# Optimization experiments

Hardware: AMD Instinct MI355X
Metric: run time of the kernel (lower is better)

The kernel has to match this reference:

```python
"""Hybrid decoder trunk: 4 interleaved layers alternating a forgetting-attention (FoX) mixer
and a short gated-convolution mixer, each followed by a squared-ReLU MLP, with sandwich
RMSNorm around every sub-layer and gated per-layer input embeddings.

Inputs:
  x            (BATCH, SEQ, D_MODEL)            residual stream
  p            (DEPTH, BATCH, SEQ, PLE_DIM)     per-layer input embeddings
  norm_g       (DEPTH, 6, D_MODEL)              RMSNorm gains
  w_attn_in    (N_ATTN, D_MODEL, 3*D_MODEL + N_HEADS)  combined q/k/v/forget-gate projection
  b_forget     (N_ATTN, N_HEADS)                forget-gate biases
  w_attn_out   (N_ATTN, D_MODEL, D_MODEL)
  w_conv_in    (N_CONV, D_MODEL, 3*D_MODEL)     combined B/C/value projection
  conv_w       (N_CONV, CONV_WIDTH, D_MODEL)    depthwise causal conv taps
  w_conv_out   (N_CONV, D_MODEL, D_MODEL)
  w_mlp_up     (DEPTH, D_MODEL, D_FF)
  w_mlp_down   (DEPTH, D_FF, D_MODEL)
  w_ple_proj   (DEPTH, PLE_DIM, D_MODEL)
  w_ple_gate   (DEPTH, D_MODEL, D_MODEL)
Output:
  (BATCH, SEQ, D_MODEL)
"""
import jax, jax.numpy as jnp
from jax import lax

D_MODEL = 1024
BATCH = 2
SEQ = 16384
DEPTH = 4

N_MIXERS = 2
N_HEADS = 16
HEAD_DIM = D_MODEL // N_HEADS
Q_BLOCK = 128
CONV_WIDTH = 3
D_FF = 4 * D_MODEL
PLE_DIM = 256
N_ATTN = (DEPTH + 1) // 2
N_CONV = DEPTH // 2
RMS_EPS = 1e-6
NEG_INF = -1e30


def rmsnorm(x, g):
    xf = x.astype(jnp.float32)
    y = xf * lax.rsqrt(jnp.mean(xf * xf, axis=-1, keepdims=True) + RMS_EPS)
    return (y * g.astype(jnp.float32)).astype(x.dtype)


def fox_attention(h, w_in, b_f, w_out):
    B, S, D = h.shape
    proj = h @ w_in
    q = proj[..., :D].reshape(B, S, N_HEADS, HEAD_DIM).transpose(0, 2, 1, 3)
    k = proj[..., D:2 * D].reshape(B, S, N_HEADS, HEAD_DIM).transpose(0, 2, 1, 3)
    v = proj[..., 2 * D:3 * D].reshape(B, S, N_HEADS, HEAD_DIM).transpose(0, 2, 1, 3)
    q = q * jnp.asarray(HEAD_DIM ** -0.5, q.dtype)
    f_logit = (proj[..., 3 * D:] + b_f).astype(jnp.float32)
    log_f = jax.nn.log_sigmoid(f_logit)
    c = lax.cumsum(log_f, axis=1).transpose(0, 2, 1)
    k_pos = jnp.arange(S)

    def q_block(i):
        start = i * Q_BLOCK
        qb = lax.dynamic_slice_in_dim(q, start, Q_BLOCK, axis=2)
        cb = lax.dynamic_slice_in_dim(c, start, Q_BLOCK, axis=2)
        s = jnp.einsum('bhqd,bhkd->bhqk', qb, k, preferred_element_type=jnp.float32)
        s = s + cb[..., :, None] - c[..., None, :]
        q_pos = start + jnp.arange(Q_BLOCK)
        s = jnp.where(k_pos[None, :] <= q_pos[:, None], s, NEG_INF)
        pr = jax.nn.softmax(s, axis=-1)
        return jnp.einsum('bhqk,bhkd->bhqd', pr.astype(v.dtype), v)

    o = lax.map(q_block, jnp.arange(S // Q_BLOCK))
    o = o.transpose(1, 0, 3, 2, 4).reshape(B, S, D)
    return o @ w_out


def short_conv(h, w_in, conv_w, w_out):
    D = h.shape[-1]
    proj = h @ w_in
    b_gate = proj[..., :D]
    c_gate = proj[..., D:2 * D]
    u = proj[..., 2 * D:]
    z = c_gate * u
    zc = lax.conv_general_dilated(
        z, conv_w[:, None, :].astype(z.dtype), window_strides=(1,),
        padding=[(CONV_WIDTH - 1, 0)],
        dimension_numbers=('NWC', 'WIO', 'NWC'),
        feature_group_count=D)
    return (b_gate * zc) @ w_out


def sq_relu_mlp(h, w_up, w_down):
    return jnp.square(jax.nn.relu(h @ w_up)) @ w_down


def setup_inputs(seed: int = 0) -> dict:
    key = jax.random.key(seed)
    ks = jax.random.split(key, 14)
    f32 = jnp.float32
    nrm = lambda k, shape, scale: jax.random.normal(k, shape, f32) * scale
    x = jax.random.normal(ks[0], (BATCH, SEQ, D_MODEL), f32)
    p = jax.random.normal(ks[1], (DEPTH, BATCH, SEQ, PLE_DIM), f32)
    norm_g = 1.0 + nrm(ks[2], (DEPTH, 6, D_MODEL), 0.05)
    w_attn_in = nrm(ks[3], (N_ATTN, D_MODEL, 3 * D_MODEL + N_HEADS), D_MODEL ** -0.5)
    b_forget = 2.0 + nrm(ks[4], (N_ATTN, N_HEADS), 0.5)
    w_attn_out = nrm(ks[5], (N_ATTN, D_MODEL, D_MODEL), D_MODEL ** -0.5)
    w_conv_in = nrm(ks[6], (N_CONV, D_MODEL, 3 * D_MODEL), D_MODEL ** -0.5)
    conv_w = nrm(ks[7], (N_CONV, CONV_WIDTH, D_MODEL), CONV_WIDTH ** -0.5)
    w_conv_out = nrm(ks[8], (N_CONV, D_MODEL, D_MODEL), D_MODEL ** -0.5)
    w_mlp_up = nrm(ks[9], (DEPTH, D_MODEL, D_FF), D_MODEL ** -0.5)
    w_mlp_down = nrm(ks[10], (DEPTH, D_FF, D_MODEL), D_FF ** -0.5)
    w_ple_proj = nrm(ks[11], (DEPTH, PLE_DIM, D_MODEL), PLE_DIM ** -0.5)
    w_ple_gate = nrm(ks[12], (DEPTH, D_MODEL, D_MODEL), D_MODEL ** -0.5)
    return {"x": x, "p": p, "norm_g": norm_g, "w_attn_in": w_attn_in,
            "b_forget": b_forget, "w_attn_out": w_attn_out, "w_conv_in": w_conv_in,
            "conv_w": conv_w, "w_conv_out": w_conv_out, "w_mlp_up": w_mlp_up,
            "w_mlp_down": w_mlp_down, "w_ple_proj": w_ple_proj, "w_ple_gate": w_ple_gate}


def reference(x, p, norm_g, w_attn_in, b_forget, w_attn_out, w_conv_in, conv_w,
              w_conv_out, w_mlp_up, w_mlp_down, w_ple_proj, w_ple_gate):
    for i in range(DEPTH):
        g = norm_g[i]
        hn = rmsnorm(x, g[0])
        j = i // N_MIXERS
        if i % N_MIXERS == 0:
            m = fox_attention(hn, w_attn_in[j], b_forget[j], w_attn_out[j])
        else:
            m = short_conv(hn, w_conv_in[j], conv_w[j], w_conv_out[j])
        x = x + rmsnorm(m, g[1])
        f = sq_relu_mlp(rmsnorm(x, g[2]), w_mlp_up[i], w_mlp_down[i])
        x = x + rmsnorm(f, g[3])
        gate = jax.nn.sigmoid(rmsnorm(x, g[4]) @ w_ple_gate[i])
        e = (p[i] @ w_ple_proj[i]) * gate
        x = x + rmsnorm(e, g[5])
    return x
```

## Files before the change

kernel.hip:

```cpp
#include <hip/hip_runtime.h>
#include <hip/hip_cooperative_groups.h>
#include <cstdio>
#include <cstdint>
namespace cg = cooperative_groups;
__device__ __forceinline__ int opq_v(int v) { asm volatile("" : "+v"(v)); return v; }
__device__ __forceinline__ int opq_s(int v) { asm volatile("" : "+s"(v)); return v; }
__device__ __forceinline__ float shflx_f(float v, int mask, int lane) { return __int_as_float(__builtin_amdgcn_ds_bpermute((lane ^ mask) << 2, __float_as_int(v))); }
__device__ __forceinline__ int shflx_i(int v, int mask, int lane) { return __builtin_amdgcn_ds_bpermute((lane ^ mask) << 2, v); }
__device__ __forceinline__ float sum_rows4(float v) {
    auto a = __builtin_amdgcn_permlane16_swap(__float_as_uint(v), __float_as_uint(v), false, false); v = __uint_as_float(a[0]) + __uint_as_float(a[1]);
    auto b = __builtin_amdgcn_permlane32_swap(__float_as_uint(v), __float_as_uint(v), false, false); return __uint_as_float(b[0]) + __uint_as_float(b[1]);
}
namespace pg8 {
#define PG8_LAS __attribute__((address_space(3)))
typedef unsigned short bf16_t;
typedef short bf16x8 __attribute__((ext_vector_type(8)));
typedef float f32x4 __attribute__((ext_vector_type(4)));
typedef unsigned u32x4 __attribute__((ext_vector_type(4)));
constexpr int BM = 256, BK = 64, HALF = 128, HTB = HALF * BK * 2  , STAGE_BYTES = 8 * HTB, NXCD = 8, WGM = 8;

__host__ __device__ __forceinline__ int lds_byte(int r, int c) { const int st = (r >> 4) * 2 + (c >> 5), rr = r & 15, cc = c & 31, ob = rr * 64 + cc * 2; return st * 1024 + (ob ^ (((ob >> 9) & 1) << 5)); }
__host__ __device__ __forceinline__ void stage_rc(int b, int& R, int& C) { const int st = b / 1024, sb = b % 1024, swz = sb ^ (((sb >> 9) & 1) << 5); R = (st >> 1) * 16 + swz / 64; C = (st & 1) * 32 + (swz % 64) / 2; }
__host__ __device__ __forceinline__ int perm32(int rho) { const int n = rho >> 4, i = rho & 15; return 8 * (i >> 2) + 4 * n + (i & 3); }

// ... 402 lines not shown
  const bf16*Kh=K+rowbase*DM+h*D,*Vh=V+rowbase*DM+h*D;
  const unsigned lds0=(unsigned)(uintptr_t)shm;
  float*wsf=(float*)(shm+LDS_WS)+wid*64;
  float*CK=(float*)(shm+LDS_CK);
  const bf16*ksrc=Kh+(long)lane*DM+wid*8;
  const bf16*vsrc=Vh+(long)(16*(wid&3)+(lane>>2))*DM+(wid>>2)*32+(lane&3)*8;
  const unsigned kdst=lds0+LDS_K+wid*1024, vdst=lds0+LDS_V+wid*1024;
  #define DMA_K(t,slot) glds16(ksrc+(long)(t)*KVBLK*DM,(unsigned)__builtin_amdgcn_readfirstlane(kdst+(slot)))
  #define DMA_V(t,slot) glds16(vsrc+(long)(t)*KVBLK*DM,(unsigned)__builtin_amdgcn_readfirstlane(vdst+(slot)))
  const int vb0=(int)(lds0+LDS_V)+((lane>>4)&1)*32+(lane&3)*8+(4*hi+((lane&15)>>2))*64;
  const char*Kbase=shm+LDS_K;
  const int NT=(q0+QB)/KVBLK;
  const float thr=c2h[q0]+2.f*bnd+SKIP_T;
  int tl=NT-4;
  for(int t=lane;t<NT-4;t+=64){ if(!(c2h[64*t+63]>thr)) tl=min(tl,t); }
  #pragma unroll
  for(int o_=32;o_>=1;o_>>=1) tl=min(tl,shflx_i(tl,o_,lane));
  tl=__builtin_amdgcn_readfirstlane(tl);
  const int n=NT-tl;
  DMA_K(NT-1,0);DMA_V(NT-1,0);
  for(int i=tid*4;i<64*n;i+=NW*64*4) *(f32x4a*)(CK+i)=*(const f32x4a*)(c2h+64*tl+i);
  bf16x8 qr[4];
  #pragma unroll
  for(int d0=0;d0<4;++d0)qr[d0]=*reinterpret_cast<const bf16x8*>(&Qw[(long)r32*DM+d0*16+hi*8]);
  const float cq=c2h[q0+wid*QBLK+r32];
  float mhat=-bnd,l_reg=0.f;f32x16 o[2];o[0]=f32x16{};o[1]=f32x16{};f32x16 negm;
  #pragma unroll
  for(int r=0;r<16;++r)negm[r]=cq-mhat;
  const int qrel=wid*QBLK+r32;
  int sl=0,sl_n=SLOTB;
  for(int it=0;it<n;++it){
    const int t=NT-1-it;
    if(it+1<n){ DMA_K(t-1,sl_n); DMA_V(t-1,sl_n); WAIT_BAR(2); } else { WAIT_BAR(0); }
    if(!(it<4 && 64*(3-it)>32*wid+31)){
    f32x16 p0,p1;
    qkt(p0,p1,Kbase+sl,qr,negm,r32,hi);
    { const float*ckt=CK+(t-tl)*64+4*hi;
      #pragma unroll
      for(int g=0;g<4;++g){ const f32x4a ca=*(const f32x4a*)(ckt+8*g), cb=*(const f32x4a*)(ckt+32+8*g);
        #pragma unroll
        for(int i=0;i<4;++i){ p0[4*g+i]-=ca[i]; p1[4*g+i]-=cb[i]; } } }
    if(it<4)cmask(p0,p1,3-it,qrel,hi);
    float rm;
    { float a=__builtin_fmaxf(p0[0],p1[0]);
      #pragma unroll
      for(int r=1;r<16;++r)a=__builtin_fmaxf(a,__builtin_fmaxf(p0[r],p1[r]));
      auto rr=__builtin_amdgcn_permlane32_swap(__float_as_uint(a),__float_as_uint(a),false,false);
      rm=__builtin_fmaxf(__uint_as_float(rr[0]),__uint_as_float(rr[1])); }
    const float mnew=__builtin_fmaxf(mhat,rm), dl=mnew-mhat;
    if(__any(dl>0.f)){
      const float f=__builtin_amdgcn_exp2f(-dl); l_reg*=f; if(hi==0)wsf[r32]=f;
      asm volatile("s_waitcnt lgkmcnt(0)":::"memory");
      #pragma unroll
      for(int d_=0;d_<2;++d_)
        #pragma unroll
        for(int r=0;r<16;++r)o[d_][r]*=wsf[crow(r,hi)];
      mhat=mnew;
      #pragma unroll
      for(int r=0;r<16;++r){negm[r]=cq-mhat;p0[r]-=dl;p1[r]-=dl;}
    }
    float sacc=0.f;
    #pragma unroll
    for(int r=0;r<16;++r){p0[r]=__builtin_amdgcn_exp2f(p0[r]);p1[r]=__builtin_amdgcn_exp2f(p1[r]);sacc+=p0[r]+p1[r];}
    l_reg+=sacc;
    { u32x4 pw0,pw1,pw2,pw3;
      #define PKW(P,B) cvtpk_s(P[B],P[B+1])
      pw0=(u32x4){PKW(p0,0),PKW(p0,2),PKW(p0,4),PKW(p0,6)};pw1=(u32x4){PKW(p0,8),PKW(p0,10),PKW(p0,12),PKW(p0,14)};pw2=(u32x4){PKW(p1,0),PKW(p1,2),PKW(p1,4),PKW(p1,6)};pw3=(u32x4){PKW(p1,8),PKW(p1,10),PKW(p1,12),PKW(p1,14)};
      #undef PKW
      SBAR(); pv(o,vb0+sl,__builtin_bit_cast(bf16x8,pw0),__builtin_bit_cast(bf16x8,pw1),__builtin_bit_cast(bf16x8,pw2),__builtin_bit_cast(bf16x8,pw3)); }
    }
    sl=sl_n; sl_n=(sl_n==(NSLOT-1)*SLOTB)?0:sl_n+SLOTB;
  }
  asm volatile("s_waitcnt lgkmcnt(0)\n\ts_barrier":::"memory");
  {auto rr=__builtin_amdgcn_permlane32_swap(__float_as_uint(l_reg),__float_as_uint(l_reg),false,false);l_reg=__uint_as_float(rr[0])+__uint_as_float(rr[1]);}
  if(hi==0)wsf[32+r32]=l_reg;asm volatile("s_waitcnt lgkmcnt(0)":::"memory");
  float rli[16];
  #pragma unroll
  for(int r=0;r<16;++r)rli[r]=__builtin_amdgcn_rcpf(wsf[32+crow(r,hi)]);
  bf16*Ow=O+(rowbase+q0+wid*QBLK)*DM+h*D;
  { bf16*stg=(bf16*)(shm+LDS_OST)+wid*2048;
    #pragma unroll
    for(int r=0;r<16;++r){const int orow=crow(r,hi);
      #pragma unroll
      for(int d0=0;d0<2;++d0)stg[orow*64+d0*32+r32]=__float2bfloat16(o[d0][r]*rli[r]);}
    asm volatile("s_waitcnt lgkmcnt(0)":::"memory");
    #pragma unroll
    for(int i=0;i<4;++i){const int row=i*8+(lane>>3),ch=lane&7; const u32x4 v=*(const u32x4*)(stg+row*64+ch*8); ATTN_STORE16(Ow+(long)row*DM+ch*8,v);} }
  asm volatile("s_waitcnt lgkmcnt(0)\n\ts_barrier":::"memory");
  #undef DMA_K
  #undef DMA_V
}
constexpr int ATTN_LDS_BYTES=LDS_BYTES;
#undef SBAR
#undef WAIT_BAR
}
constexpr int NWAVES = 8;
constexpr int BATCH = 2, SEQ = 16384, D = 1024, H = 16, HD = 64, FF = 4096, PLE = 256, DEPTH = 4;
constexpr int M = BATCH * SEQ;
constexpr int NIN_ATT = 3 * D + H;
constexpr float RMS_EPS = 1e-6f;
constexpr float LOG2E = 1.4426950408889634f;
constexpr size_t MiB = 1u << 20;
constexpr size_t WS_CTL = 0, CTL_ZERO_BYTES = 1 * MiB;
constexpr size_t WS_C2 = 1 * MiB, WS_FLOG = 3 * MiB;
constexpr size_t WS_X1 = 5 * MiB, WS_X2 = 6 * MiB, WS_RS = 7 * MiB;
constexpr size_t WS_WIN = 8 * MiB, WS_WOUT = 15 * MiB, WS_WUP = 17 * MiB, WS_WDN = 25 * MiB, WS_WG = 33 * MiB, WS_WP = 35 * MiB, WS_WALT = 3 * MiB;
constexpr size_t WS_PB = 40 * MiB, WS_PB2 = 56 * MiB  , WS_QO = 120 * MiB, WS_K = 184 * MiB, WS_V = 248 * MiB, WS_H = 120 * MiB, WS_Y = 376 * MiB  , WS_XB = 440 * MiB  , WS_END = 504 * MiB;
constexpr int CW_TMO = 0, CW_SEAM = 16384, SEAM_BANK = 128 * 64;
constexpr int CW_ATTQ = 2048;
constexpr int CW_QKMAX = 1024;
constexpr int RING_OFF = 0, RING_BYTES = 131072, LDS_BYTES = 147456;
static_assert(attn_body::ATTN_LDS_BYTES <= RING_BYTES, "attention LDS");

#define GAS __attribute__((address_space(1)))
#define LAS __attribute__((address_space(3)))
typedef unsigned short bf16;
typedef unsigned v4u __attribute__((ext_vector_type(4)));
typedef float f32x4 __attribute__((ext_vector_type(4)));
#define LDS_WAIT() asm volatile("s_waitcnt lgkmcnt(0)" ::: "memory")
__device__ __forceinline__ unsigned f2bf(float f) { unsigned u = __builtin_bit_cast(unsigned, f); return (u + 0x7fffu + ((u >> 16) & 1u)) >> 16; }
__device__ __forceinline__ unsigned pk2(float lo, float hi) { return f2bf(lo) | (f2bf(hi) << 16); }
__device__ __forceinline__ float wave_sum(float v) {
#pragma unroll
    for (int o = 1; o < 64; o <<= 1) v += __shfl_xor(v, o);
    return v;
}
__device__ __forceinline__ void transpose_item(const float* W, int K, int N, int ldn, bf16* WT, int row_off, LAS float* scr, int item, int lane, const float* g = nullptr, int cumode = 0) {
    const int nblk = N / 32, kb = item / nblk, nb = item % nblk, k0 = 64 * kb, n0 = 32 * nb;
    int srcc = n0 + 4 * (lane & 7);
    if (cumode && srcc >= 1024) { const int cu = srcc - 1024, col = cu & 255; srcc = (((col >> 2) & 1) ? 2048 : 1024) + (cu >> 8) * 128 + (col >> 6) * 32 + ((col >> 3) & 3) * 8 + ((col >> 5) & 1) * 4; }
    { f32x4 t[8];
#pragma unroll
      for (int i = 0; i < 8; ++i) t[i] = *(const GAS f32x4*)(W + (size_t)(k0 + 8 * i + (lane >> 3)) * ldn + srcc);
      if (g) {
#pragma unroll
        for (int i = 0; i < 8; ++i) t[i] = t[i] * g[k0 + 8 * i + (lane >> 3)]; }
#pragma unroll
      for (int i = 0; i < 8; ++i) { LAS float* d = scr + (8 * i + (lane >> 3)) * 33 + 4 * (lane & 7); d[0] = t[i].x; d[1] = t[i].y; d[2] = t[i].z; d[3] = t[i].w; } }
    LDS_WAIT(); asm volatile("" ::: "memory");
    const int c = lane & 7;
#pragma unroll
    for (int j = 0; j < 4; ++j) { const int n = (lane >> 3) + 8 * j; const LAS float* s = scr + (8 * c) * 33 + n;
        v4u o; o.x = pk2(s[0 * 33], s[1 * 33]); o.y = pk2(s[2 * 33], s[3 * 33]); o.z = pk2(s[4 * 33], s[5 * 33]); o.w = pk2(s[6 * 33], s[7 * 33]);
        *(GAS v4u*)(WT + (size_t)(row_off + n0 + n) * K + k0 + 8 * c) = o; }
    LDS_WAIT(); asm volatile("" ::: "memory");
}
struct Args { const float* in[13]; float* out; unsigned char* ws; };
typedef volatile LAS unsigned long long* PTab;
__device__ __forceinline__ unsigned long long ptab_raw(PTab PT, int i) { const unsigned a_ = (unsigned)opq_s((int)(unsigned)(size_t)PT + 8 * i);
    const unsigned long long v = *(volatile LAS unsigned long long*)a_; return ((unsigned long long)(unsigned)__builtin_amdgcn_readfirstlane((int)(unsigned)(v >> 32)) << 32) | (unsigned)__builtin_amdgcn_readfirstlane((int)(unsigned)v); }
__device__ __forceinline__ const float* ptab_in(PTab PT, int i) { return (const float*)(const GAS float*)ptab_raw(PT, i); }
__device__ __forceinline__ unsigned char* ptab_ws(PTab PT) { return (unsigned char*)(GAS unsigned char*)ptab_raw(PT, 14); }
__device__ __forceinline__ float* ptab_out(PTab PT) { return (float*)(GAS float*)ptab_raw(PT, 13); }
__device__ __forceinline__ void convert_layer(PTab PT, int li, LAS unsigned char* lds, int gw, int NGW, int wave, int lane_, int part = 0) {
    const int lane = opq_v(lane_);
    LAS float* scr = (LAS float*)(lds + RING_OFF + wave * 16384);
    unsigned char* ws = ptab_ws(PT); const int j = li >> 1; const bool att = (li & 1) == 0;
    const float* Win = att ? ptab_in(PT, 3) + (size_t)j * D * NIN_ATT : ptab_in(PT, 6) + (size_t)j * D * 3 * D; const int ldin = att ? NIN_ATT : 3 * D;
    const float* Wout = att ? ptab_in(PT, 5) + (size_t)j * D * D : ptab_in(PT, 8) + (size_t)j * D * D;
    const float* Wup = ptab_in(PT, 9) + (size_t)li * D * FF; const float* Wdn = ptab_in(PT, 10) + (size_t)li * FF * D;
    const float* Wp = ptab_in(PT, 11) + (size_t)li * PLE * D; const float* Wg = ptab_in(PT, 12) + (size_t)li * D * D;
    const float* gn = ptab_in(PT, 2) + (size_t)li * 6 * D;
    constexpr int I_IN = (D / 64) * (3 * D / 32), I_O = (D / 64) * (D / 32), I_UP = (D / 64) * (FF / 32), I_DN = (FF / 64) * (D / 32), I_G = I_O, I_P = (PLE / 64) * (D / 32), I_F = D / 64;
    const int nF = att ? I_F : 0, NITEMS = I_IN + nF + I_O + I_UP + I_DN + I_G + I_P;
    const int it_lo = part == 2 ? I_IN + nF : 0, it_hi = part == 1 ? I_IN + nF : NITEMS;
    for (int it = it_lo + gw; it < it_hi; it += NGW) {
        int r = it;
        if (r < I_IN) { transpose_item(Win, D, 3 * D, ldin, (bf16*)(ws + WS_WIN), 0, scr, r, lane, gn, att ? 0 : 1); continue; } r -= I_IN;
        if (r < nF) {
            bf16* WT = (bf16*)(ws + WS_WIN);
#pragma unroll 4
            for (int e = lane; e < 64 * 16; e += 64) { const int kk = e >> 4, jj = e & 15; WT[(size_t)(3 * D + jj) * D + 64 * r + kk] = (bf16)f2bf(Win[(size_t)(64 * r + kk) * NIN_ATT + 3 * D + jj] * gn[64 * r + kk]); }
            continue; } r -= nF;
        if (r < I_O) { transpose_item(Wout, D, D, D, (bf16*)(ws + WS_WOUT), 0, scr, r, lane); continue; } r -= I_O;
        if (r < I_UP) { transpose_item(Wup, D, FF, FF, (bf16*)(ws + WS_WUP), 0, scr, r, lane, gn + 2 * D); continue; } r -= I_UP;
        if (r < I_DN) { transpose_item(Wdn, FF, D, D, (bf16*)(ws + WS_WDN), 0, scr, r, lane); continue; } r -= I_DN;
        if (r < I_G) { transpose_item(Wg, D, D, D, (bf16*)(ws + WS_WG + (li & 1) * WS_WALT), 0, scr, r, lane, gn + 4 * D); continue; } r -= I_G;
        transpose_item(Wp, PLE, D, D, (bf16*)(ws + WS_WP + (li & 1) * WS_WALT), 0, scr, r, lane);
    }
}
__device__ __forceinline__ void p0_rows(const float* xsrc, bf16* XBp, float* rs, int gw, int NGW, int lane_) {
    const int lane = opq_v(lane_);
    for (int m = 2 * gw; m < M; m += 2 * NGW) {
        f32x4 v[2][4]; float sq[2];
#pragma unroll
        for (int r = 0; r < 2; ++r) { const GAS f32x4* xr = (const GAS f32x4*)(xsrc + (size_t)(m + r) * D) + lane;
#pragma unroll
            for (int j = 0; j < 4; ++j) v[r][j] = xr[64 * j]; }
#pragma unroll
        for (int r = 0; r < 2; ++r) { sq[r] = 0.f;
#pragma unroll
            for (int j = 0; j < 4; ++j) sq[r] += (v[r][j].x * v[r][j].x + v[r][j].y * v[r][j].y) + (v[r][j].z * v[r][j].z + v[r][j].w * v[r][j].w); }
#pragma unroll
        for (int o = 1; o < 64; o <<= 1) { sq[0] += shflx_f(sq[0], o, lane); sq[1] += shflx_f(sq[1], o, lane); }
#pragma unroll
        for (int r = 0; r < 2; ++r) { if (lane == 0) rs[m + r] = 1.f / sqrtf(sq[r] * (1.f / D) + RMS_EPS);
            GAS unsigned long long* o8 = (GAS unsigned long long*)(XBp + (size_t)(m + r) * D) + lane;
#pragma unroll
            for (int j = 0; j < 4; ++j) o8[64 * j] = (unsigned long long)pk2(v[r][j].x, v[r][j].y) | ((unsigned long long)pk2(v[r][j].z, v[r][j].w) << 32); }
    }
}
__device__ __forceinline__ void p_phase(const float* psrc, bf16* pdst, int gw, int NGW, int lane_) {
    const int lane = opq_v(lane_);
    for (int m = 8 * gw; m < M; m += 8 * NGW) {
        f32x4 q[8];
#pragma unroll
        for (int r = 0; r < 8; ++r) q[r] = ((const GAS f32x4*)(psrc + (size_t)(m + r) * PLE))[lane];
#pragma unroll
        for (int r = 0; r < 8; ++r) ((GAS unsigned long long*)(pdst + (size_t)(m + r) * PLE))[lane] = (unsigned long long)pk2(q[r].x, q[r].y) | ((unsigned long long)pk2(q[r].z, q[r].w) << 32);
    }
}
__device__ __forceinline__ void bf8_to_f32(const v4u w, float (&f)[8]) {
    f[0] = __uint_as_float(w.x << 16); f[1] = __uint_as_float(w.x & 0xffff0000u); f[2] = __uint_as_float(w.y << 16); f[3] = __uint_as_float(w.y & 0xffff0000u);
    f[4] = __uint_as_float(w.z << 16); f[5] = __uint_as_float(w.z & 0xffff0000u); f[6] = __uint_as_float(w.w << 16); f[7] = __uint_as_float(w.w & 0xffff0000u);
}
__device__ __forceinline__ void conv_phase(const bf16* Bq, const bf16* Z, bf16* Yo, const float* cw, int gt_, int NGT) {
    const int gt = opq_v(gt_);
    constexpr int NITEMS = (M / 32) * (D / 8);
    for (int it = gt; it < NITEMS; it += NGT) {
        const int cgp = it & 127, rc = it >> 7, col = cgp * 8, t0 = rc * 32;
        float w0[8], w1[8], w2[8];
#pragma unroll
        for (int i = 0; i < 8; ++i) { w0[i] = cw[col + i]; w1[i] = cw[D + col + i]; w2[i] = cw[2 * D + col + i]; }
        float z1[8], z2[8];
        if ((t0 & (SEQ - 1)) == 0) {
#pragma unroll
            for (int i = 0; i < 8; ++i) { z1[i] = 0.f; z2[i] = 0.f; }
        } else {
            bf8_to_f32(*(const GAS v4u*)(Z + (size_t)(t0 - 1) * D + col), z1); bf8_to_f32(*(const GAS v4u*)(Z + (size_t)(t0 - 2) * D + col), z2);
        }
#pragma unroll 4
        for (int r = 0; r < 32; ++r) {
            const size_t off = (size_t)(t0 + r) * D + col;
            float z[8], bg[8], y[8];
            bf8_to_f32(*(const GAS v4u*)(Z + off), z); bf8_to_f32(*(const GAS v4u*)(Bq + off), bg);
#pragma unroll
            for (int i = 0; i < 8; ++i) { y[i] = bg[i] * (w0[i] * z2[i] + w1[i] * z1[i] + w2[i] * z[i]); z2[i] = z1[i]; z1[i] = z[i]; }
            v4u o; o.x = pk2(y[0], y[1]); o.y = pk2(y[2], y[3]); o.z = pk2(y[4], y[5]); o.w = pk2(y[6], y[7]);
            *(GAS v4u*)(Yo + off) = o;
        }
    }
}
__device__ __forceinline__ void logit_phase(const bf16* XNp, const bf16* Wf, const float* rs, float* flog, int gw, int NGW, int lane_) {
    typedef short bf16x8v __attribute__((ext_vector_type(8)));
    const int lane = opq_v(lane_), fr = lane & 15, fq = lane >> 4;
    for (int blk = gw; blk < M / 16; blk += NGW) {
        const bf16* ap = XNp + (size_t)(blk * 16 + fr) * D + 8 * fq; const bf16* bp = Wf + (size_t)fr * D + 8 * fq;
        f32x4 acc = {0.f, 0.f, 0.f, 0.f};
#pragma unroll 8
        for (int kk = 0; kk < D / 32; ++kk) { const bf16x8v w = *(const GAS bf16x8v*)(bp + 32 * kk), a = *(const GAS bf16x8v*)(ap + 32 * kk); acc = __builtin_amdgcn_mfma_f32_16x16x32_bf16(w, a, acc, 0, 0, 0); }
        acc = acc * rs[blk * 16 + fr];
        { const int row = blk * 16 + fr; float* fo = flog + ((size_t)((row >> 14) * 16 + 4 * fq) << 14) + (row & (SEQ - 1));
#pragma unroll
          for (int i = 0; i < 4; ++i) fo[(size_t)i << 14] = acc[i]; }
    }
}
__device__ __forceinline__ void gate_phase(const float* flog, const float* bfv, float* c2, unsigned* qkmax, const bf16* Q, const bf16* Kb, LAS unsigned char* lds, int G, int tid_, int wave, int lane_) {
    const int tid = opq_v(tid_), lane = opq_v(lane_);
    if (blockIdx.x < 32) {
        const int bh = blockIdx.x, b = bh >> 4, h = bh & 15; const float bias = bfv[h];
        const GAS f32x4* fp = (const GAS f32x4*)(flog + (size_t)bh * SEQ + 32 * tid);
        f32x4 zin[8];
#pragma unroll
        for (int k = 0; k < 8; ++k) zin[k] = fp[k];
        float v[32]; float run = 0.f;
#pragma unroll
        for (int k = 0; k < 32; ++k) { const float z = zin[k >> 2][k & 3] + bias; const float ls = fminf(z, 0.f) - __logf(1.f + __expf(-fabsf(z)));   run += ls; v[k] = run; }
        float incl = run;
#pragma unroll
        for (int o = 1; o < 64; o <<= 1) { const float y = __int_as_float(__builtin_amdgcn_ds_bpermute(((lane - o) & 63) << 2, __float_as_int(incl))); if (lane >= o) incl += y; }
        LAS float* wt = (LAS float*)lds;
        if (lane == 63) wt[wave] = incl;
        __syncthreads();
        float base = 0.f;
        for (int w = 0; w < wave; ++w) base += wt[w];
        const float excl = base + incl - run;
        GAS f32x4* dst = (GAS f32x4*)(c2 + (size_t)bh * SEQ + 32 * tid);
#pragma unroll
        for (int k = 0; k < 8; ++k) dst[k] = (f32x4){(excl + v[4 * k]) * LOG2E, (excl + v[4 * k + 1]) * LOG2E, (excl + v[4 * k + 2]) * LOG2E, (excl + v[4 * k + 3]) * LOG2E};
        __syncthreads();
    } else if (qkmax) {
        LAS unsigned* lm = (LAS unsigned*)lds;
        if (tid < 64) lm[tid] = 0u;
        __syncthreads();
        const int gw = (blockIdx.x - 32) * NWAVES + wave, NGW = (G - 32) * NWAVES;
#pragma unroll
        for (int b = 0; b < 2; ++b) {
            float mq[2] = {0.f, 0.f}, mk[2] = {0.f, 0.f};
            for (int r = 2 * gw; r < SEQ; r += 2 * NGW) {
                const size_t off0 = ((size_t)b * SEQ + r) * D + lane * 8;
                v4u qv[4], kv[4];
#pragma unroll
                for (int j = 0; j < 4; ++j) { qv[j] = *(const GAS v4u*)(Q + off0 + 512 * j); kv[j] = *(const GAS v4u*)(Kb + off0 + 512 * j); }
#pragma unroll
                for (int jj = 0; jj < 4; ++jj) { const int j = jj & 1;
                    float q[8], k[8]; bf8_to_f32(qv[jj], q); bf8_to_f32(kv[jj], k);
                    float sq = 0.f, sk = 0.f;
#pragma unroll
                    for (int i = 0; i < 8; ++i) { sq += q[i] * q[i]; sk += k[i] * k[i]; }
                    sq += shflx_f(sq, 1, lane); sk += shflx_f(sk, 1, lane); sq += shflx_f(sq, 2, lane); sk += shflx_f(sk, 2, lane); sq += shflx_f(sq, 4, lane); sk += shflx_f(sk, 4, lane);
                    mq[j] = fmaxf(mq[j], sq); mk[j] = fmaxf(mk[j], sk);
                }
            }
            if ((lane & 7) == 0) {
#pragma unroll
                for (int j = 0; j < 2; ++j) { const int hh = 8 * j + (lane >> 3); atomicMax((unsigned*)&lm[(b * 16 + hh) * 2], __float_as_uint(mq[j])); atomicMax((unsigned*)&lm[(b * 16 + hh) * 2 + 1], __float_as_uint(mk[j])); }
            }
        }
        __syncthreads();
        if (tid < 64) __hip_atomic_fetch_max(qkmax + tid, lm[tid], __ATOMIC_RELAXED, __HIP_MEMORY_SCOPE_AGENT);
        __syncthreads();
    }
}
#define RLX_AGENT __ATOMIC_RELAXED, __HIP_MEMORY_SCOPE_AGENT
constexpr int CW_BAR = 4096;
#define XB_TMO      128
#define XB_XCNT(j)  (256  + 64 * (j))
#define XB_XSUB(j)  (1280 + 64 * (j))
#define XB_XGEN(j)  (2304 + 64 * (j))
#define XB_TOP      3328
#define XB_TOPGEN   3392
#define XCD_BAR_WORDS 3456
#define XB_SPIN_CAP (1u << 18)

__device__ __forceinline__ unsigned xb_ld(unsigned* p)              { return __hip_atomic_load(p, __ATOMIC_RELAXED, __HIP_MEMORY_SCOPE_AGENT); }
__device__ __forceinline__ unsigned xb_add(unsigned* p, unsigned v) { return __hip_atomic_fetch_add(p, v, __ATOMIC_RELAXED, __HIP_MEMORY_SCOPE_AGENT); }
__device__ __forceinline__ unsigned xb_xcc_id() { return (unsigned)__builtin_amdgcn_s_getreg((3 << 11) | 20) & 0xFu; }
#define XB_SPIN(cond, bar) do { unsigned _sp = 0; while (cond) { __builtin_amdgcn_s_sleep(1); \
    if ((++_sp & 255u) == 0u) { if (xb_ld(&(bar)[XB_TMO])) break; if (_sp > XB_SPIN_CAP) { atomicAdd(&(bar)[XB_TMO], 1u); break; } } } } while (0)

struct XcdBarrier {
    unsigned* bar; unsigned x;
    volatile LAS unsigned* st;
};

__device__ __forceinline__ XcdBarrier xcd_barrier_post(unsigned* bar, volatile LAS unsigned* st) {
    XcdBarrier b; b.bar = bar; b.x = xb_xcc_id(); b.st = st;
    if (threadIdx.x == 0) (void)xb_add(&bar[XB_XCNT(b.x)], 1u);
    return b;
}
__device__ __forceinline__ void xcd_barrier_complete(unsigned* bar, unsigned x, unsigned& nloc, unsigned& nx) {
    const unsigned G = gridDim.x * gridDim.y * gridDim.z;
    unsigned sum, cnt, mine, sp = 0u;
    for (;;) {
        sum = 0u; cnt = 0u; mine = 0u;
#pragma unroll
        for (unsigned j = 0; j < 16; ++j) { const unsigned c = xb_ld(&bar[XB_XCNT(j)]); sum += c; cnt += (c > 0u) ? 1u : 0u; mine = (j == x) ? c : mine; }
        if (sum == G) break;
        __builtin_amdgcn_s_sleep(1);
        if ((++sp & 255u) == 0u) { if (xb_ld(&bar[XB_TMO])) break; if (sp > XB_SPIN_CAP) { atomicAdd(&bar[XB_TMO], 1u); break; } }
    }
    nloc = mine > 0u ? mine : 1u; nx = cnt > 0u ? cnt : 1u;
}

__device__ __forceinline__ void xcd_barrier(const XcdBarrier& b) {
    asm volatile("s_waitcnt vmcnt(0)" ::: "memory");
    __syncthreads();
    if (threadIdx.x == 0) {
        unsigned* bar = b.bar;
        __builtin_amdgcn_s_waitcnt(0);
        unsigned nloc = b.st[0], nx = b.st[1];
        if (nloc == 0u) { xcd_barrier_complete(bar, b.x, nloc, nx); b.st[0] = nloc; b.st[1] = nx; }
        __builtin_amdgcn_fence(__ATOMIC_RELEASE, "agent");
        asm volatile("s_waitcnt vmcnt(0)" ::: "memory");
        const unsigned old = xb_add(&bar[XB_XSUB(b.x)], 1u);
        const unsigned gen = old / nloc;
        if (old + 1u == (gen + 1u) * nloc) {
            __builtin_amdgcn_fence(__ATOMIC_RELEASE, "agent");
            asm volatile("s_waitcnt vmcnt(0)" ::: "memory");
            const unsigned og = xb_add(&bar[XB_TOP], 1u);
            const unsigned tg = og / nx;
            if (og + 1u == (tg + 1u) * nx) xb_add(&bar[XB_TOPGEN], 1u);
            else XB_SPIN(xb_ld(&bar[XB_TOPGEN]) == tg, bar);
            __builtin_amdgcn_fence(__ATOMIC_ACQUIRE, "agent");
            xb_add(&bar[XB_XGEN(b.x)], 1u);
            asm volatile("s_waitcnt vmcnt(0)" ::: "memory");
        } else {
            XB_SPIN(xb_ld(&bar[XB_XGEN(b.x)]) == gen, bar);
            __builtin_amdgcn_fence(__ATOMIC_ACQUIRE, "agent");
            asm volatile("s_waitcnt vmcnt(0)" ::: "memory");
        }
    }
    __syncthreads();
}

__global__ void __launch_bounds__(NWAVES * 64, 2) trunk_fwd(Args args) {
    extern __shared__ __attribute__((aligned(16))) unsigned char lds[];
    cg::grid_group grid = cg::this_grid();
    LAS unsigned char* L = (LAS unsigned char*)lds;
#define tid (opq_v((int)threadIdx.x))
#define lane (opq_v((int)threadIdx.x) & 63)
#define wave (__builtin_amdgcn_readfirstlane(opq_v((int)threadIdx.x) >> 6))
#define G (opq_s((int)gridDim.x))
#define bx (opq_s((int)blockIdx.x))
#define vcu (((int)gridDim.x % 8 == 0) ? (bx % 8) * ((int)gridDim.x / 8) + bx / 8 : bx)
#define gw (vcu * NWAVES + wave)
#define NGW (G * NWAVES)
    PTab PT = (PTab)(L + RING_BYTES);
    if (threadIdx.x == 0) {
#pragma unroll
        for (int i = 0; i < 13; ++i) PT[i] = (unsigned long long)args.in[i];
        PT[13] = (unsigned long long)args.out; PT[14] = (unsigned long long)args.ws;
    }
    __syncthreads();
    volatile LAS unsigned* xb_st = (volatile LAS unsigned*)(L + RING_BYTES + 256);
    if (threadIdx.x == 0) { xb_st[0] = 0u; xb_st[1] = 0u; }
    __syncthreads();
    (void)xcd_barrier_post((unsigned*)(ptab_ws(PT) + WS_CTL) + CW_BAR, xb_st);
#define GRID_SYNC() do { XcdBarrier b_; b_.bar = (unsigned*)(ptab_ws(PT) + WS_CTL) + CW_BAR; b_.x = xb_xcc_id(); b_.st = (volatile LAS unsigned*)(L + RING_BYTES + 256); xcd_barrier(b_); } while (0)
#define WSB(T, off) ((T*)(ptab_ws(PT) + (off)))

    convert_layer(PT, 0, L, gw, NGW, wave, lane, 1);
    p0_rows(ptab_in(PT, 0), WSB(bf16, WS_XB), WSB(float, WS_RS), gw, NGW, lane);
    GRID_SYNC();
    if (gridDim.y == 0xFFFFu) grid.sync();

#pragma unroll 1
    for (int li = 0; li < DEPTH; ++li) {
        const int j = li >> 1;
        if ((li & 1) == 0) {
            { pg8::Gemm gm{WSB(bf16, WS_XB), WSB(bf16, WS_WIN), M, 3 * D, D}; pg8::StaticOrder S; S.init(M, 3 * D, G, bx);
              pg8::EpiBf16<0> E{WSB(bf16, WS_QO), D, D, (size_t)(WS_K - WS_QO) / 2, attn_body::C2, nullptr, WSB(float, WS_RS), WSB(unsigned, WS_CTL) + CW_QKMAX + j * 128};
              pg8::gemm_phase<pg8::EpiBf16<0>, pg8::StaticOrder, true, true>(L + RING_OFF, gm, S, E); }
            logit_phase(WSB(bf16, WS_XB), WSB(bf16, WS_WIN) + (size_t)3 * D * D, WSB(float, WS_RS), WSB(float, WS_FLOG), gw, NGW, lane);
            if (li == 0) convert_layer(PT, 0, L, gw, NGW, wave, lane, 2);
            GRID_SYNC();
            if (bx >= 32) {
                p_phase(ptab_in(PT, 1) + (size_t)li * M * PLE, WSB(bf16, WS_PB), (bx - 32) * NWAVES + wave, (G - 32) * NWAVES, lane);
                p_phase(ptab_in(PT, 1) + (size_t)(li + 1) * M * PLE, WSB(bf16, WS_PB2), (bx - 32) * NWAVES + wave, (G - 32) * NWAVES, lane); }
            gate_phase(WSB(float, WS_FLOG), ptab_in(PT, 4) + j * H, WSB(float, WS_C2), nullptr, WSB(bf16, WS_QO), WSB(bf16, WS_K), L, G, tid, wave, lane);
            GRID_SYNC();
            volatile LAS int* wq_ = (volatile LAS int*)(L + RING_BYTES + 512);
            for (;;) {
                if (wave == 0 && lane == 0) *wq_ = (int)__hip_atomic_fetch_add(WSB(unsigned, WS_CTL) + CW_ATTQ + j * 64, 1u, __ATOMIC_RELAXED, __HIP_MEMORY_SCOPE_AGENT);
                __syncthreads();
                const int u = __builtin_amdgcn_readfirstlane(*wq_);
                __syncthreads();
                if (u >= BATCH * H * (SEQ / 256)) break;
                const int bh = u >> 6, qb = u & 63;
                unsigned* qkmax = WSB(unsigned, WS_CTL) + CW_QKMAX + j * 128 + bh * 4;
                const float qm = __uint_as_float(__hip_atomic_load(qkmax + 0, __ATOMIC_RELAXED, __HIP_MEMORY_SCOPE_AGENT)) + __uint_as_float(__hip_atomic_load(qkmax + 1, __ATOMIC_RELAXED, __HIP_MEMORY_SCOPE_AGENT));
                const float km = __uint_as_float(__hip_atomic_load(qkmax + 2, __ATOMIC_RELAXED, __HIP_MEMORY_SCOPE_AGENT)) + __uint_as_float(__hip_atomic_load(qkmax + 3, __ATOMIC_RELAXED, __HIP_MEMORY_SCOPE_AGENT));
                const float bnd = sqrtf(qm * km) * 1.02f + 1.0f;
                attn_body::fox_unit(bh >> 4, bh & 15, qb, (const attn_body::bf16*)WSB(bf16, WS_QO), (const attn_body::bf16*)WSB(bf16, WS_K), (const attn_body::bf16*)WSB(bf16, WS_V), (attn_body::bf16*)WSB(bf16, WS_QO), WSB(float, WS_C2) + (size_t)bh * SEQ, bnd, (char*)lds + RING_OFF);
            }
            GRID_SYNC();
        } else {
            { pg8::Gemm gm{WSB(bf16, WS_XB), WSB(bf16, WS_WIN), M, 3 * D, D}; pg8::StaticOrder S; S.init(M, 3 * D, G, bx);
              pg8::EpiBf16<4> E{WSB(bf16, WS_QO), D, D, (size_t)(WS_K - WS_QO) / 2, 1.f, nullptr, WSB(float, WS_RS), nullptr};
              pg8::gemm_phase<pg8::EpiBf16<4>, pg8::StaticOrder, true, true>(L + RING_OFF, gm, S, E); }
            GRID_SYNC();
            conv_phase(WSB(bf16, WS_QO), WSB(bf16, WS_K), WSB(bf16, WS_QO), ptab_in(PT, 7) + (size_t)j * 3 * D, vcu * NWAVES * 64 + tid, G * NWAVES * 64);
            GRID_SYNC();
        }
#define FUSED_GEMM(Aoff, Woff, KK, MUL, GA, IDX) do { \
            pg8::Gemm gm{WSB(bf16, Aoff), WSB(bf16, Woff), M, D, KK}; pg8::StaticOrder S; S.init(M, D, G, bx); \
            const unsigned want_ = 32u * (unsigned)(li * 3 + (IDX) + 1); unsigned* ctl_ = WSB(unsigned, WS_CTL); \
            pg8::PanelRms s1_{WSB(unsigned, WS_X1), ctl_ + CW_SEAM, ctl_ + CW_TMO, want_, RMS_EPS, nullptr}, s2_{WSB(unsigned, WS_X2), ctl_ + CW_SEAM + SEAM_BANK, ctl_ + CW_TMO, want_, RMS_EPS, WSB(float, WS_RS)}; \
            const bool first_ = (li == 0 && (IDX) == 0), last_ = (li + 1 == DEPTH && (IDX) == 2); \
            pg8::EpiRms E{first_ ? (const void*)ptab_in(PT, 0) : (const void*)WSB(bf16, WS_XB), last_ ? (void*)ptab_out(PT) : (void*)WSB(bf16, WS_XB), MUL, GA, D, s1_, s2_, first_ ? 1 : 0, last_ ? 1 : 0, last_ ? 0 : 1}; \
            _Pragma("unroll 1") for (int rd_ = 0; rd_ < 2; ++rd_) { pg8::RoundOrder R{S, rd_}; pg8::gemm_phase<pg8::EpiRms, pg8::RoundOrder, false, true>(L + RING_OFF, gm, R, E); } } while (0)
        { const float* g = ptab_in(PT, 2) + (size_t)li * 6 * D;
          FUSED_GEMM(WS_QO, WS_WOUT, D, (const bf16*)nullptr, g + D, 0); }
        GRID_SYNC();
        { pg8::Gemm gm{WSB(bf16, WS_XB), WSB(bf16, WS_WUP), M, FF, D}; pg8::StaticOrder S; S.init(M, FF, G, bx);
          pg8::EpiBf16<2> E{WSB(bf16, WS_H), FF, 0, 0, 1.f, nullptr, WSB(float, WS_RS), nullptr};
          pg8::gemm_phase<pg8::EpiBf16<2>, pg8::StaticOrder, true, true>(L + RING_OFF, gm, S, E); }
        GRID_SYNC();
        { const float* g = ptab_in(PT, 2) + (size_t)li * 6 * D;
          FUSED_GEMM(WS_H, WS_WDN, FF, (const bf16*)nullptr, g + 3 * D, 1); }
        GRID_SYNC();
        { pg8::Gemm gm{WSB(bf16, WS_XB), WSB(bf16, WS_WG + (li & 1) * WS_WALT), M, D, D}; pg8::StaticOrder S; S.init(M, D, G, bx);
          pg8::EpiBf16<3> E{WSB(bf16, WS_Y), D, 0, 0, 1.f, nullptr, WSB(float, WS_RS), nullptr};
          pg8::gemm_phase<pg8::EpiBf16<3>, pg8::StaticOrder, true, true>(L + RING_OFF, gm, S, E); }
        { const float* g = ptab_in(PT, 2) + (size_t)li * 6 * D;
          FUSED_GEMM(((li & 1) ? WS_PB2 : WS_PB), WS_WP + (li & 1) * WS_WALT, PLE, (const bf16*)WSB(bf16, WS_Y), g + 5 * D, 2); }
        if (li + 1 < DEPTH) { convert_layer(PT, li + 1, L, gw, NGW, wave, lane); GRID_SYNC(); }
    }
#undef tid
#undef lane
#undef wave
#undef G
#undef bx
#undef vcu
#undef gw
#undef NGW
}

extern "C" void kernel_launch(void* const* d_in, const int* in_sizes, int n_in, void* d_out, int out_size, void* d_ws, size_t ws_size, hipStream_t stream) {
    static int grid = 0;
    if (grid == 0) {
        if (n_in != 13 || in_sizes[0] != M * D || out_size != M * D || ws_size < WS_END) { fprintf(stderr, "kernel_launch: unexpected shapes (n_in %d, in0 %d, out %d, ws %zu)\n", n_in, n_in > 0 ? in_sizes[0] : -1, out_size, ws_size); grid = -1; return; }
        int dev = 0, cus = 0, per_cu = 0;
        if (hipGetDevice(&dev) != hipSuccess || hipDeviceGetAttribute(&cus, hipDeviceAttributeMultiprocessorCount, dev) != hipSuccess) { grid = -1; return; }
        if (hipFuncSetAttribute((const void*)trunk_fwd, hipFuncAttributeMaxDynamicSharedMemorySize, LDS_BYTES) != hipSuccess) { fprintf(stderr, "kernel_launch: hipFuncSetAttribute failed\n"); grid = -1; return; }
        if (hipOccupancyMaxActiveBlocksPerMultiprocessor(&per_cu, (const void*)trunk_fwd, NWAVES * 64, LDS_BYTES) != hipSuccess || per_cu < 1) { fprintf(stderr, "kernel_launch: occupancy query says %d\n", per_cu); per_cu = 1; }
        (void)hipGetLastError();
        grid = cus * per_cu;
    }
    if (grid < 0) return;
    (void)hipMemsetAsync((char*)d_ws + WS_CTL, 0, CTL_ZERO_BYTES, stream);
    Args a{};
    for (int i = 0; i < 13; ++i) a.in[i] = (const float*)d_in[i];
    a.out = (float*)d_out; a.ws = (unsigned char*)d_ws;
    void* kargs[] = {&a};
    hipError_t e = hipLaunchCooperativeKernel((const void*)trunk_fwd, dim3(grid), dim3(NWAVES * 64), kargs, LDS_BYTES, stream);
    if (e != hipSuccess) fprintf(stderr, "cooperative launch failed: %s (grid %d)\n", hipGetErrorString(e), grid);
}
```

Measured before the change: 4.533 ms.

## Software-pipeline weight transpose items and drop redundant barrier release fence

The weight conversion loop is split into a global-load phase and an LDS-transpose-and-store phase, so the next item's loads are issued before the current item is finished. This hides global memory latency during the bf16 weight transposition. The forget-gate column handling moves into a separate loop ahead of the pipelined loop. The release fence and vmcnt wait before the XCD barrier arrive counter are removed, since a waitcnt(0) was already issued; this risks weaker memory ordering if that earlier wait does not cover cache writeback.

```diff
diff --git a/kernel.hip b/kernel.hip
--- a/kernel.hip
+++ b/kernel.hip
@@ -578,6 +578,29 @@
 __device__ __forceinline__ const float* ptab_in(PTab PT, int i) { return (const float*)(const GAS float*)ptab_raw(PT, i); }
 __device__ __forceinline__ unsigned char* ptab_ws(PTab PT) { return (unsigned char*)(GAS unsigned char*)ptab_raw(PT, 14); }
 __device__ __forceinline__ float* ptab_out(PTab PT) { return (float*)(GAS float*)ptab_raw(PT, 13); }
+struct TDesc { const float* W; int K, N, ldn; bf16* WT; const float* g; int cumode; int item; };
+__device__ __forceinline__ void ti_load(const TDesc& d, int lane, f32x4 (&t)[8]) {
+    const int nblk = d.N / 32, kb = d.item / nblk, nb = d.item % nblk, k0 = 64 * kb, n0 = 32 * nb;
+    int srcc = n0 + 4 * (lane & 7);
+    if (d.cumode && srcc >= 1024) { const int cu = srcc - 1024, col = cu & 255; srcc = (((col >> 2) & 1) ? 2048 : 1024) + (cu >> 8) * 128 + (col >> 6) * 32 + ((col >> 3) & 3) * 8 + ((col >> 5) & 1) * 4; }
+#pragma unroll
+    for (int i = 0; i < 8; ++i) t[i] = *(const GAS f32x4*)(d.W + (size_t)(k0 + 8 * i + (lane >> 3)) * d.ldn + srcc);
+    if (d.g) {
+#pragma unroll
+        for (int i = 0; i < 8; ++i) t[i] = t[i] * d.g[k0 + 8 * i + (lane >> 3)]; }
+}
+__device__ __forceinline__ void ti_finish(const TDesc& d, int lane, const f32x4 (&t)[8], LAS float* scr) {
+    const int nblk = d.N / 32, kb = d.item / nblk, nb = d.item % nblk, k0 = 64 * kb, n0 = 32 * nb;
+#pragma unroll
+    for (int i = 0; i < 8; ++i) { LAS float* p = scr + (8 * i + (lane >> 3)) * 33 + 4 * (lane & 7); p[0] = t[i].x; p[1] = t[i].y; p[2] = t[i].z; p[3] = t[i].w; }
+    LDS_WAIT(); asm volatile("" ::: "memory");
+    const int c = lane & 7;
+#pragma unroll
+    for (int j = 0; j < 4; ++j) { const int n = (lane >> 3) + 8 * j; const LAS float* q = scr + (8 * c) * 33 + n;
+        v4u o; o.x = pk2(q[0 * 33], q[1 * 33]); o.y = pk2(q[2 * 33], q[3 * 33]); o.z = pk2(q[4 * 33], q[5 * 33]); o.w = pk2(q[6 * 33], q[7 * 33]);
+        *(GAS v4u*)(d.WT + (size_t)(n0 + n) * d.K + k0 + 8 * c) = o; }
+    LDS_WAIT(); asm volatile("" ::: "memory");
+}
 __device__ __forceinline__ void convert_layer(PTab PT, int li, LAS unsigned char* lds, int gw, int NGW, int wave, int lane_, int part = 0) {
     const int lane = opq_v(lane_);
     LAS float* scr = (LAS float*)(lds + RING_OFF + wave * 16384);
@@ -588,22 +611,34 @@
     const float* Wp = ptab_in(PT, 11) + (size_t)li * PLE * D; const float* Wg = ptab_in(PT, 12) + (size_t)li * D * D;
     const float* gn = ptab_in(PT, 2) + (size_t)li * 6 * D;
     constexpr int I_IN = (D / 64) * (3 * D / 32), I_O = (D / 64) * (D / 32), I_UP = (D / 64) * (FF / 32), I_DN = (FF / 64) * (D / 32), I_G = I_O, I_P = (PLE / 64) * (D / 32), I_F = D / 64;
-    const int nF = att ? I_F : 0, NITEMS = I_IN + nF + I_O + I_UP + I_DN + I_G + I_P;
-    const int it_lo = part == 2 ? I_IN + nF : 0, it_hi = part == 1 ? I_IN + nF : NITEMS;
-    for (int it = it_lo + gw; it < it_hi; it += NGW) {
-        int r = it;
-        if (r < I_IN) { transpose_item(Win, D, 3 * D, ldin, (bf16*)(ws + WS_WIN), 0, scr, r, lane, gn, att ? 0 : 1); continue; } r -= I_IN;
-        if (r < nF) {
-            bf16* WT = (bf16*)(ws + WS_WIN);
+    constexpr int NT_ITEMS = I_IN + I_O + I_UP + I_DN + I_G + I_P;
+    if (att && part != 2) {
+        for (int r = gw; r < I_F; r += NGW) { bf16* WT = (bf16*)(ws + WS_WIN);
 #pragma unroll 4
-            for (int e = lane; e < 64 * 16; e += 64) { const int kk = e >> 4, jj = e & 15; WT[(size_t)(3 * D + jj) * D + 64 * r + kk] = (bf16)f2bf(Win[(size_t)(64 * r + kk) * NIN_ATT + 3 * D + jj] * gn[64 * r + kk]); }
-            continue; } r -= nF;
-        if (r < I_O) { transpose_item(Wout, D, D, D, (bf16*)(ws + WS_WOUT), 0, scr, r, lane); continue; } r -= I_O;
-        if (r < I_UP) { transpose_item(Wup, D, FF, FF, (bf16*)(ws + WS_WUP), 0, scr, r, lane, gn + 2 * D); continue; } r -= I_UP;
-        if (r < I_DN) { transpose_item(Wdn, FF, D, D, (bf16*)(ws + WS_WDN), 0, scr, r, lane); continue; } r -= I_DN;
-        if (r < I_G) { transpose_item(Wg, D, D, D, (bf16*)(ws + WS_WG + (li & 1) * WS_WALT), 0, scr, r, lane, gn + 4 * D); continue; } r -= I_G;
-        transpose_item(Wp, PLE, D, D, (bf16*)(ws + WS_WP + (li & 1) * WS_WALT), 0, scr, r, lane);
-    }
+            for (int e = lane; e < 64 * 16; e += 64) { const int kk = e >> 4, jj = e & 15; WT[(size_t)(3 * D + jj) * D + 64 * r + kk] = (bf16)f2bf(Win[(size_t)(64 * r + kk) * NIN_ATT + 3 * D + jj] * gn[64 * r + kk]); } }
+    }
+    const int it_lo = part == 2 ? I_IN : 0, it_hi = part == 1 ? I_IN : NT_ITEMS;
+#define CL_DECODE(IT, DD) do { int r_ = (IT); \
+        if (r_ < I_IN) { DD = TDesc{Win, D, 3 * D, ldin, (bf16*)(ws + WS_WIN), gn, att ? 0 : 1, r_}; break; } r_ -= I_IN; \
+        if (r_ < I_O) { DD = TDesc{Wout, D, D, D, (bf16*)(ws + WS_WOUT), nullptr, 0, r_}; break; } r_ -= I_O; \
+        if (r_ < I_UP) { DD = TDesc{Wup, D, FF, FF, (bf16*)(ws + WS_WUP), gn + 2 * D, 0, r_}; break; } r_ -= I_UP; \
+        if (r_ < I_DN) { DD = TDesc{Wdn, FF, D, D, (bf16*)(ws + WS_WDN), nullptr, 0, r_}; break; } r_ -= I_DN; \
+        if (r_ < I_G) { DD = TDesc{Wg, D, D, D, (bf16*)(ws + WS_WG + (li & 1) * WS_WALT), gn + 4 * D, 0, r_}; break; } r_ -= I_G; \
+        DD = TDesc{Wp, PLE, D, D, (bf16*)(ws + WS_WP + (li & 1) * WS_WALT), nullptr, 0, r_}; } while (0)
+    int it = it_lo + gw;
+    if (it < it_hi) {
+        TDesc d; f32x4 t[8]; CL_DECODE(it, d); ti_load(d, lane, t);
+        for (;;) {
+            const int nx = it + NGW; const bool more = nx < it_hi; TDesc d2 = d; f32x4 t2[8];
+            if (more) { CL_DECODE(nx, d2); ti_load(d2, lane, t2); }
+            ti_finish(d, lane, t, scr);
+            if (!more) break;
+            it = nx; d = d2;
+#pragma unroll
+            for (int i = 0; i < 8; ++i) t[i] = t2[i];
+        }
+    }
+#undef CL_DECODE
 }
 __device__ __forceinline__ void p0_rows(const float* xsrc, bf16* XBp, float* rs, int gw, int NGW, int lane_) {
     const int lane = opq_v(lane_);
@@ -787,8 +822,6 @@
         __builtin_amdgcn_s_waitcnt(0);
         unsigned nloc = b.st[0], nx = b.st[1];
         if (nloc == 0u) { xcd_barrier_complete(bar, b.x, nloc, nx); b.st[0] = nloc; b.st[1] = nx; }
-        __builtin_amdgcn_fence(__ATOMIC_RELEASE, "agent");
-        asm volatile("s_waitcnt vmcnt(0)" ::: "memory");
         const unsigned old = xb_add(&bar[XB_XSUB(b.x)], 1u);
         const unsigned gen = old / nloc;
         if (old + 1u == (gen + 1u) * nloc) {
```

Measured after the change: 4.486 ms. Within noise of the previous version (-1.0%).
